# Performance work log

Hardware: AMD Instinct MI355X
Metric: run time of the kernel (lower is better)

## Reference

```python
"""Hybrid bidirectional encoder layer (Hymba-style parallel head groups).

One combined input projection feeds two token mixers that read the same
pre-RMSNormed input:
  A) differential attention (4 heads, two softmax maps per head, learned lambda)
  B) windowed grouped-query attention (8 q heads / 2 kv heads, +-128 window,
     learned per-head sink logit), evaluated in banded 128-query blocks.
Both mixers use QK RMS-norm and a shared T5 relative-position bias table
(32 bidirectional log-spaced buckets, one column per attention head).
Their outputs are concatenated and sent through one output projection.
The channel mixer is a gated MLP with a centred depthwise conv (width 3)
on the gate branch before SiLU.

Inputs : x_prompt (BATCH, SEQ, D_MODEL), x_sample (DEC_BATCH, DEC_SEQ, D_MODEL)
Outputs: (y_prompt (BATCH, SEQ, D_MODEL), y_sample (DEC_BATCH, DEC_SEQ, D_MODEL))
"""
import math
import jax, jax.numpy as jnp
from jax import lax

D_MODEL = 1024
BATCH = 8
SEQ = 2048
DEPTH = 1
DEC_BATCH = 16
DEC_SEQ = 2048

HEAD_DIM = 64
DIFF_HEADS = 4
WIN_HEADS = 8
WIN_KV_HEADS = 2
WIN_GROUP = WIN_HEADS // WIN_KV_HEADS
WINDOW = 128
BLOCK = 128
N_BUCKETS = 32
MAX_DISTANCE = 128
N_BIAS_HEADS = DIFF_HEADS + WIN_HEADS
D_FF = 2816
CONV_WIDTH = 3
EPS = 1e-6
NEG_INF = -1e30

DIFF_QK_W = DIFF_HEADS * 2 * HEAD_DIM
DIFF_V_W = DIFF_HEADS * 2 * HEAD_DIM
WIN_Q_W = WIN_HEADS * HEAD_DIM
WIN_KV_W = WIN_KV_HEADS * HEAD_DIM
D_IN = 2 * DIFF_QK_W + DIFF_V_W + WIN_Q_W + 2 * WIN_KV_W
D_MIX = DIFF_V_W + WIN_Q_W
SPLIT_POINTS = (DIFF_QK_W, 2 * DIFF_QK_W, 2 * DIFF_QK_W + DIFF_V_W,
                2 * DIFF_QK_W + DIFF_V_W + WIN_Q_W,
                2 * DIFF_QK_W + DIFF_V_W + WIN_Q_W + WIN_KV_W)


def rms_norm(x, g):
    xf = x.astype(jnp.float32)
    y = xf * lax.rsqrt(jnp.mean(xf * xf, axis=-1, keepdims=True) + EPS)
    return (y * g.astype(jnp.float32)).astype(x.dtype)


def rel_bucket(rel):
    """T5 bidirectional relative-position bucket; rel = key_pos - query_pos."""
    nb = N_BUCKETS // 2
    max_exact = nb // 2
    ret = jnp.where(rel > 0, nb, 0)
    n = jnp.abs(rel)
    nf = jnp.maximum(n, 1).astype(jnp.float32)
    large = max_exact + (jnp.log(nf / max_exact) / math.log(MAX_DISTANCE / max_exact)
                         * (nb - max_exact)).astype(jnp.int32)
    large = jnp.minimum(large, nb - 1)
    return ret + jnp.where(n < max_exact, n, large)


def diff_attention(q, k, v, bias_table, lam):
    """q,k: (B,S,H,2,D) normed; v: (B,S,H,2D). Dense bidirectional, swept in query blocks."""
    B, S = q.shape[0], q.shape[1]
    nb = S // BLOCK
    scale = HEAD_DIM ** -0.5
    table = bias_table[:, :DIFF_HEADS]
    kpos = jnp.arange(S)
    qb = q.reshape(B, nb, BLOCK, DIFF_HEADS, 2, HEAD_DIM).transpose(1, 0, 2, 3, 4, 5)
    lam32 = lam.astype(jnp.float32)

    def one_block(args):
        n, qblk = args
        qpos = n * BLOCK + jnp.arange(BLOCK)
        bias = table[rel_bucket(kpos[None, :] - qpos[:, None])]
        s = jnp.einsum('bqhmd,bkhmd->bhmqk', qblk, k).astype(jnp.float32) * scale
        s = s + bias.transpose(2, 0, 1)[None, :, None].astype(jnp.float32)
        p = jax.nn.softmax(s, axis=-1)
        a = p[:, :, 0] - lam32 * p[:, :, 1]
        return jnp.einsum('bhqk,bkhe->bqhe', a.astype(v.dtype), v)

    out = lax.map(one_block, (jnp.arange(nb), qb))
    return out.transpose(1, 0, 2, 3, 4).reshape(B, S, DIFF_HEADS, 2 * HEAD_DIM)


def window_attention(q, k, v, bias_table, sink):
    """q: (B,S,HQ,D); k,v: (B,S,HKV,D). Banded blocks, +-WINDOW, sink logit per head."""
    B, S = q.shape[0], q.shape[1]
    nb = S // BLOCK
    scale = HEAD_DIM ** -0.5
    qb = q.reshape(B, nb, BLOCK, WIN_KV_HEADS, WIN_GROUP, HEAD_DIM)

    def band(t):
        tp = jnp.pad(t, ((0, 0), (BLOCK, BLOCK), (0, 0), (0, 0)))
        tp = tp.reshape(B, nb + 2, BLOCK, WIN_KV_HEADS, HEAD_DIM)
        return jnp.concatenate([tp[:, :-2], tp[:, 1:-1], tp[:, 2:]], axis=2)

    kb, vb = band(k), band(v)
    qi = jnp.arange(BLOCK)
    kj = jnp.arange(3 * BLOCK) - BLOCK
    rel = kj[None, :] - qi[:, None]
    bias = bias_table[rel_bucket(rel)][..., DIFF_HEADS:]
    bias = bias.transpose(2, 0, 1).reshape(WIN_KV_HEADS, WIN_GROUP, BLOCK, 3 * BLOCK)
    kpos = jnp.arange(nb)[:, None] * BLOCK + kj[None, :]
    valid = ((jnp.abs(rel) <= WINDOW)[None]
             & (kpos >= 0)[:, None, :] & (kpos < S)[:, None, :])
    s = jnp.einsum('bnqhgd,bnkhd->bnhgqk', qb, kb).astype(jnp.float32) * scale
    s = s + bias[None, None].astype(jnp.float32)
    s = jnp.where(valid[None, :, None, None], s, NEG_INF)
    sink_col = jnp.broadcast_to(
        sink.astype(jnp.float32).reshape(1, 1, WIN_KV_HEADS, WIN_GROUP, 1, 1),
        s.shape[:-1] + (1,))
    p = jax.nn.softmax(jnp.concatenate([s, sink_col], axis=-1), axis=-1)[..., :-1]
    out = jnp.einsum('bnhgqk,bnkhd->bnqhgd', p.astype(v.dtype), vb)
    return out.reshape(B, S, WIN_HEADS * HEAD_DIM)


def dwconv_centered(u, w, b):
    """Depthwise conv over positions, width CONV_WIDTH, centred, zero padded. u: (B,S,C)."""
    S = u.shape[1]
    pad = CONV_WIDTH // 2
    up = jnp.pad(u, ((0, 0), (pad, pad), (0, 0)))
    return sum(up[:, i:i + S] * w[i] for i in range(CONV_WIDTH)) + b


def encoder_layer(x, layer_idx, norm_attn_g, w_in, diff_q_norm_g, diff_k_norm_g,
                  diff_lambda_q1, diff_lambda_k1, diff_lambda_q2, diff_lambda_k2,
                  diff_subln_g, win_q_norm_g, win_k_norm_g, win_sink, rel_bias,
                  w_out, norm_ffn_g, w_gate, w_up, conv_w, conv_b, w_down):
    B, S = x.shape[0], x.shape[1]
    h = rms_norm(x, norm_attn_g)
    proj = h @ w_in
    dq, dk, dv, wq, wk, wv = jnp.split(proj, SPLIT_POINTS, axis=-1)

    dq = rms_norm(dq.reshape(B, S, DIFF_HEADS, 2, HEAD_DIM), diff_q_norm_g)
    dk = rms_norm(dk.reshape(B, S, DIFF_HEADS, 2, HEAD_DIM), diff_k_norm_g)
    dv = dv.reshape(B, S, DIFF_HEADS, 2 * HEAD_DIM)
    lam_init = 0.8 - 0.6 * math.exp(-0.3 * layer_idx)
    lam = (jnp.exp(jnp.sum(diff_lambda_q1.astype(jnp.float32) * diff_lambda_k1.astype(jnp.float32)))
           - jnp.exp(jnp.sum(diff_lambda_q2.astype(jnp.float32) * diff_lambda_k2.astype(jnp.float32)))
           + lam_init)
    o_a = diff_attention(dq, dk, dv, rel_bias, lam)
    o_a = (rms_norm(o_a, diff_subln_g) * (1.0 - lam_init)).reshape(B, S, DIFF_V_W)

    wq = rms_norm(wq.reshape(B, S, WIN_HEADS, HEAD_DIM), win_q_norm_g)
    wk = rms_norm(wk.reshape(B, S, WIN_KV_HEADS, HEAD_DIM), win_k_norm_g)
    wv = wv.reshape(B, S, WIN_KV_HEADS, HEAD_DIM)
    o_b = window_attention(wq, wk, wv, rel_bias, win_sink)

    x = x + jnp.concatenate([o_a, o_b], axis=-1) @ w_out

    h = rms_norm(x, norm_ffn_g)
    u = dwconv_centered(h @ w_gate, conv_w, conv_b)
    x = x + (jax.nn.silu(u) * (h @ w_up)) @ w_down
    return x


def setup_inputs(seed: int = 0) -> dict:
    key = jax.random.key(seed)
    ks = jax.random.split(key, 22)
    f32 = jnp.float32

    def nrm(k, shape, scale):
        return jax.random.normal(k, shape, f32) * scale

    def gain(k, shape):
        return 1.0 + 0.05 * jax.random.normal(k, shape, f32)

    return {
        'x_prompt': nrm(ks[0], (BATCH, SEQ, D_MODEL), 1.0),
        'x_sample': nrm(ks[1], (DEC_BATCH, DEC_SEQ, D_MODEL), 1.0),
        'norm_attn_g': gain(ks[2], (DEPTH, D_MODEL)),
        'w_in': nrm(ks[3], (DEPTH, D_MODEL, D_IN), D_MODEL ** -0.5),
        'diff_q_norm_g': gain(ks[4], (DEPTH, HEAD_DIM)),
        'diff_k_norm_g': gain(ks[5], (DEPTH, HEAD_DIM)),
        'diff_lambda_q1': nrm(ks[6], (DEPTH, HEAD_DIM), 0.1),
        'diff_lambda_k1': nrm(ks[7], (DEPTH, HEAD_DIM), 0.1),
        'diff_lambda_q2': nrm(ks[8], (DEPTH, HEAD_DIM), 0.1),
        'diff_lambda_k2': nrm(ks[9], (DEPTH, HEAD_DIM), 0.1),
        'diff_subln_g': gain(ks[10], (DEPTH, 2 * HEAD_DIM)),
        'win_q_norm_g': gain(ks[11], (DEPTH, HEAD_DIM)),
        'win_k_norm_g': gain(ks[12], (DEPTH, HEAD_DIM)),
        'win_sink': nrm(ks[13], (DEPTH, WIN_HEADS), 0.5),
        'rel_bias': nrm(ks[14], (N_BUCKETS, N_BIAS_HEADS), 0.5),
        'w_out': nrm(ks[15], (DEPTH, D_MIX, D_MODEL), D_MIX ** -0.5),
        'norm_ffn_g': gain(ks[16], (DEPTH, D_MODEL)),
        'w_gate': nrm(ks[17], (DEPTH, D_MODEL, D_FF), D_MODEL ** -0.5),
        'w_up': nrm(ks[18], (DEPTH, D_MODEL, D_FF), D_MODEL ** -0.5),
        'conv_w': nrm(ks[19], (DEPTH, CONV_WIDTH, D_FF), CONV_WIDTH ** -0.5),
        'conv_b': nrm(ks[20], (DEPTH, D_FF), 0.02),
        'w_down': nrm(ks[21], (DEPTH, D_FF, D_MODEL), D_FF ** -0.5),
    }


def reference(x_prompt, x_sample, norm_attn_g, w_in, diff_q_norm_g, diff_k_norm_g,
              diff_lambda_q1, diff_lambda_k1, diff_lambda_q2, diff_lambda_k2,
              diff_subln_g, win_q_norm_g, win_k_norm_g, win_sink, rel_bias,
              w_out, norm_ffn_g, w_gate, w_up, conv_w, conv_b, w_down):
    def run(x):
        for l in range(DEPTH):
            x = encoder_layer(
                x, l, norm_attn_g[l], w_in[l], diff_q_norm_g[l], diff_k_norm_g[l],
                diff_lambda_q1[l], diff_lambda_k1[l], diff_lambda_q2[l], diff_lambda_k2[l],
                diff_subln_g[l], win_q_norm_g[l], win_k_norm_g[l], win_sink[l], rel_bias,
                w_out[l], norm_ffn_g[l], w_gate[l], w_up[l], conv_w[l], conv_b[l], w_down[l])
        return x

    y_prompt = run(x_prompt)
    y_sample = run(x_sample)
    return (y_prompt, y_sample)
```

## Files before the change

kernel.hip:

```cpp
#include <hip/hip_runtime.h>
#include <hip/hip_bf16.h>
#include <cstdio>
#include <cstdint>

#ifndef MK_N_LAUNCHES
#define MK_N_LAUNCHES 1
#endif

#define LAS __attribute__((address_space(3)))
#define GAS __attribute__((address_space(1)))
typedef unsigned short bf16_t;
typedef short bf16x8 __attribute__((ext_vector_type(8)));
typedef short s16x4 __attribute__((ext_vector_type(4)));
typedef float f32x2 __attribute__((ext_vector_type(2)));
typedef float f32x4 __attribute__((ext_vector_type(4)));
typedef float f32x16 __attribute__((ext_vector_type(16)));
typedef unsigned u32x2 __attribute__((ext_vector_type(2)));
typedef unsigned u32x4 __attribute__((ext_vector_type(4)));
typedef __bf16 bf16x2_t __attribute__((ext_vector_type(2)));

constexpr int DM = 1024, SEQ = 2048, NSEQ = 24, NTOK = NSEQ * SEQ, TOK_P = 8 * SEQ;
constexpr int DIN = 2304, DFF = 2816;
constexpr int C_DQ = 0, C_DK = 512, C_DV = 1024, C_WQ = 1536, C_WK = 2048, C_WV = 2176;
constexpr int NBH = 12;
constexpr float EPS = 1e-6f, LOG2E = 1.4426950408889634f, QSCALE = 0.125f * LOG2E;
constexpr float LAM_INIT = 0.2f;
constexpr int NWAVES = 8;

__device__ __forceinline__ unsigned cvtpk(float lo, float hi) { f32x2 v = {lo, hi}; bf16x2_t b = __builtin_convertvector(v, bf16x2_t); return __builtin_bit_cast(unsigned, b); }
__device__ __forceinline__ u32x4 pack8(f32x4 a, f32x4 b) { u32x4 w; w.x = cvtpk(a[0], a[1]); w.y = cvtpk(a[2], a[3]); w.z = cvtpk(b[0], b[1]); w.w = cvtpk(b[2], b[3]); return w; }
__device__ __forceinline__ float dot4(f32x4 a) { return (a[0] * a[0] + a[1] * a[1]) + (a[2] * a[2] + a[3] * a[3]); }

__device__ __forceinline__ unsigned q4(float a, float b, float c, float d) {
    const unsigned ua = __float_as_uint(a + 12582912.0f), ub = __float_as_uint(b + 12582912.0f), uc = __float_as_uint(c + 12582912.0f), ud = __float_as_uint(d + 12582912.0f);
    return (ua & 0xffu) | ((ub & 0xffu) << 8) | ((uc & 0xffu) << 16) | (ud << 24);
}
namespace pg8 {
constexpr int BM = 256, BK = 64, HALF = 128, HTB = HALF * BK * 2, STAGE_BYTES = 8 * HTB, NXCD = 8, WGM = 8;
__host__ __device__ __forceinline__ int lds_byte(int r, int c) { const int st = (r >> 4) * 2 + (c >> 5), rr = r & 15, cc = c & 31, ob = rr * 64 + cc * 2; return st * 1024 + (ob ^ (((ob >> 9) & 1) << 5)); }
__host__ __device__ __forceinline__ void stage_rc(int b, int& R, int& C) { const int st = b / 1024, sb = b % 1024, swz = sb ^ (((sb >> 9) & 1) << 5); R = (st >> 1) * 16 + swz / 64; C = (st & 1) * 32 + (swz % 64) / 2; }
__host__ __device__ __forceinline__ int perm32(int rho) { const int n = rho >> 4, i = rho & 15; return 8 * (i >> 2) + 4 * n + (i & 3); }

typedef int v4i32_t __attribute__((ext_vector_type(4)));
struct Unit { int pm, pn; };
struct Gemm { const bf16_t* A; const bf16_t* Bt; int K; int arows; };

struct StaticOrder {
    int nM, nN, nwg, G, c, rev;
    __device__ void init(int nM_, int nN_, int G_, int c_, int rev_ = 0) { nM = nM_; nN = nN_; nwg = nM * nN; G = G_; c = c_; rev = rev_; }
    __device__ bool next(int i, Unit& u) const {
        const int nr = (nwg - c + G - 1) / G; if (i >= nr) return false;
// ... 124 lines not shown
#pragma unroll
        for (int ai = 0; ai < 2; ++ai)
#pragma unroll
            for (int m = 0; m < 4; ++m) { const int rl = ai * HALF + wr * 64 + m * 16 + fr; const float inv = xl[2048 + rl];
                signed char* qp = x1q + (size_t)(rowbase + rl) * DM + col0;
#pragma unroll
                for (int bj = 0; bj < 2; ++bj) { const f32x4 b0 = acc[ai][bj][m][0] * inv, b1 = acc[ai][bj][m][1] * inv;
                    u32x2 o; o.x = q4(b0[0], b0[1], b0[2], b0[3]); o.y = q4(b1[0], b1[1], b1[2], b1[3]);
                    *(u32x2*)(qp + 32 * bj) = o; } }
    }
};

__device__ __forceinline__ float dpp8(float x) { return __builtin_bit_cast(float, __builtin_amdgcn_mov_dpp(__builtin_bit_cast(int, x), 0x128, 0xf, 0xf, true)); }
struct EpiDown {
    static constexpr bool PERM = true;
    const bf16_t* __restrict__ x1b; float* __restrict__ out;
    __device__ __forceinline__ void pre(const Unit&, int, int) const {}
    __device__ __forceinline__ void operator()(const f32x4 (&acc)[2][2][4][2], const Unit& u, int wr, int wc, int fr, int fq, int lane) const {
        const int col0 = u.pn * BM + wc * 32 + 8 * fq; const bool hi8 = (fr & 8) != 0;
        u32x4 w[2][4][2];
#pragma unroll
        for (int ai = 0; ai < 2; ++ai)
#pragma unroll
            for (int m = 0; m < 4; ++m) { const size_t off = (size_t)(u.pm * BM + ai * HALF + wr * 64 + m * 16 + fr) * DM + col0;
#pragma unroll
                for (int bj = 0; bj < 2; ++bj) w[ai][m][bj] = *(const u32x4*)(x1b + off + bj * HALF); }
#pragma unroll
        for (int ai = 0; ai < 2; ++ai)
#pragma unroll
            for (int m = 0; m < 4; ++m) { const size_t off = (size_t)(u.pm * BM + ai * HALF + wr * 64 + m * 16 + fr) * DM + col0;
#pragma unroll
                for (int bj = 0; bj < 2; ++bj) { const u32x4 ww = w[ai][m][bj];
                    f32x4 r0, r1;
                    r0[0] = __uint_as_float(ww.x << 16); r0[1] = __uint_as_float(ww.x & 0xffff0000u); r0[2] = __uint_as_float(ww.y << 16); r0[3] = __uint_as_float(ww.y & 0xffff0000u);
                    r1[0] = __uint_as_float(ww.z << 16); r1[1] = __uint_as_float(ww.z & 0xffff0000u); r1[2] = __uint_as_float(ww.w << 16); r1[3] = __uint_as_float(ww.w & 0xffff0000u);
                    const f32x4 q0 = r0 + acc[ai][bj][m][0], q1 = r1 + acc[ai][bj][m][1];
                    f32x4 qx; qx[0] = dpp8(q1[0]); qx[1] = dpp8(q1[1]); qx[2] = dpp8(q1[2]); qx[3] = dpp8(q1[3]);
                    const long d1 = hi8 ? (long)(4 - 8 * DM) : 0, d2 = hi8 ? 0 : (long)(4 + 8 * DM);
                    *(f32x4*)(out + off + bj * HALF + d1) = hi8 ? qx : q0; *(f32x4*)(out + off + bj * HALF + d2) = hi8 ? q0 : qx; } }
    }
};

template <int CTRL> __device__ __forceinline__ float dppz(float x) { return __builtin_bit_cast(float, __builtin_amdgcn_update_dpp(0, __builtin_bit_cast(int, x), CTRL, 0xf, 0xf, true)); }
struct EpiFfn {
    static constexpr bool PERM = true;
    bf16_t* act; const float* fa; const float* swm; const float* cw; const float* cb; LAS float* xl;
    __device__ __forceinline__ void pre(const Unit& u, int wid, int lane_) const {
        int lane = lane_; asm volatile("" : "+v"(lane));
        const int tok0 = 254 * u.pm - 1;
        if (wid >= 4) { int tok = tok0 + 64 * (wid - 4) + lane; tok = tok < 0 ? 0 : (tok > NTOK - 1 ? NTOK - 1 : tok);
            __builtin_amdgcn_global_load_lds((const unsigned*)(fa + tok), (LAS unsigned*)((LAS char*)xl + 4096 + (wid - 4) * 256), 4, 0, 0); }
        if (wid == 2) __builtin_amdgcn_global_load_lds((const unsigned*)(swm + u.pn * 256 + lane * 4), (LAS unsigned*)((LAS char*)xl + 5120), 16, 0, 0);
        if (wid < 2) { const float* src = (wid == 0 ? (lane < 32 ? cw : cw + DFF) : (lane < 32 ? cw + 2 * DFF : cb)) + u.pn * 128 + (lane & 31) * 4;
            __builtin_amdgcn_global_load_lds((const unsigned*)src, (LAS unsigned*)((LAS char*)xl + 20480 + wid * 1024), 16, 0, 0); }
    }
    template <int AI, int M, bool MASK>
    __device__ __forceinline__ void conv_rows(const f32x4 (&acc)[2][2][4][2], const f32x4 (&w0)[2], const f32x4 (&w1)[2], const f32x4 (&w2)[2], const f32x4 (&bb)[2],
                                              int tok, int rl, int G, int xc, int fr, int ch0) const {
        const bool pcut = MASK && (tok & (SEQ - 1)) == 0, ncut = MASK && (tok & (SEQ - 1)) == SEQ - 1;
        f32x4 r0, r1;
#pragma unroll
        for (int n = 0; n < 2; ++n) { f32x4 res;
            f32x4 ex = (f32x4){0.f, 0.f, 0.f, 0.f};
            if (M == 0) { if (G > 0) ex = *(const LAS f32x4*)(xl + (2 * (G - 1) + 1) * 128 + xc + 4 * n); ex = fr == 0 ? ex : (f32x4){0.f, 0.f, 0.f, 0.f}; }
            if (M == 3) { if (G < 3) ex = *(const LAS f32x4*)(xl + (2 * (G + 1)) * 128 + xc + 4 * n); ex = fr == 15 ? ex : (f32x4){0.f, 0.f, 0.f, 0.f}; }
#pragma unroll
            for (int i = 0; i < 4; ++i) {
                const float own = acc[AI][0][M][n][i];
                float pr = dppz<0x111>(own);
                pr += (M > 0) ? dppz<0x10F>(acc[AI][0][M > 0 ? M - 1 : 0][n][i]) : ex[i];
                float nx = dppz<0x101>(own);
                nx += (M < 3) ? dppz<0x11F>(acc[AI][0][M < 3 ? M + 1 : 3][n][i]) : ex[i];
                if (MASK) { pr = pcut ? 0.f : pr; nx = ncut ? 0.f : nx; }
                const float uc = fmaf(w0[n][i], pr, fmaf(w1[n][i], own, fmaf(w2[n][i], nx, bb[n][i])));
                const float sg = uc * __builtin_amdgcn_rcpf(1.0f + __builtin_amdgcn_exp2f(-LOG2E * uc));
                res[i] = sg * acc[AI][1][M][n][i];
            }
            if (n == 0) r0 = res; else r1 = res; }
        if (rl != 0 && rl != 255 && tok < NTOK) *(u32x4*)(act + (size_t)tok * DFF + ch0) = pack8(r0, r1);
    }
    __device__ __forceinline__ void operator()(f32x4 (&acc)[2][2][4][2], const Unit& u, int wr, int wc, int fr, int fq, int lane) const {
        const int ch0 = u.pn * 128 + wc * 32 + 8 * fq;
        const int tok0 = 254 * u.pm - 1;
        int fql = fq; asm volatile("" : "+v"(fql));
        const int xc = wc * 32 + 8 * fql;
        f32x4 su[2];
#pragma unroll
        for (int n = 0; n < 2; ++n) su[n] = *(const LAS f32x4*)(xl + 1280 + 128 + xc + 4 * n) * (1.0f / 127.0f);
#pragma unroll
        for (int ai = 0; ai < 2; ++ai)
#pragma unroll
            for (int m = 0; m < 4; ++m) { const float rs = xl[1024 + ai * HALF + wr * 64 + m * 16 + fr];
#pragma unroll
                for (int n = 0; n < 2; ++n) { const f32x4 rsu = su[n] * rs;
// ... 4 lines not shown
            if (fr == 0) { *(LAS f32x4*)(xl + (2 * G) * 128 + xc) = acc[ai][0][0][0]; *(LAS f32x4*)(xl + (2 * G) * 128 + xc + 4) = acc[ai][0][0][1]; }
            if (fr == 15) { *(LAS f32x4*)(xl + (2 * G + 1) * 128 + xc) = acc[ai][0][3][0]; *(LAS f32x4*)(xl + (2 * G + 1) * 128 + xc + 4) = acc[ai][0][3][1]; } }
        asm volatile("s_waitcnt lgkmcnt(0)" ::: "memory"); __builtin_amdgcn_s_barrier(); asm volatile("" ::: "memory"); __builtin_amdgcn_sched_barrier(0);
        f32x4 w0[2], w1[2], w2[2], bb[2];
#pragma unroll
        for (int n = 0; n < 2; ++n) { const LAS float* wl = xl + 5120 + xc + 4 * n; const f32x4 sgc = *(const LAS f32x4*)(xl + 1280 + xc + 4 * n) * (1.0f / 127.0f);
            w0[n] = *(const LAS f32x4*)(wl) * sgc; w1[n] = *(const LAS f32x4*)(wl + 128) * sgc; w2[n] = *(const LAS f32x4*)(wl + 256) * sgc; bb[n] = *(const LAS f32x4*)(wl + 384); }
#define FFN_ROWS(AI, M) do { const int tb_ = tok0 + AI * HALF + wr * 64 + M * 16; const int G_ = 2 * AI + wr; \
        conv_rows<AI, M, true>(acc, w0, w1, w2, bb, tb_ + fr, AI * HALF + wr * 64 + M * 16 + fr, G_, xc, fr, ch0); \
        if ((M) & 1) __builtin_amdgcn_sched_barrier(0); } while (0)
        FFN_ROWS(0, 0); FFN_ROWS(0, 1); FFN_ROWS(0, 2); FFN_ROWS(0, 3); FFN_ROWS(1, 0); FFN_ROWS(1, 1); FFN_ROWS(1, 2); FFN_ROWS(1, 3);
#undef FFN_ROWS
    }
};

template <class Epi, class Sched, bool ALIGN_EPI = true, bool SP2 = true, bool I8 = false>
__device__ __forceinline__ void gemm_phase(LAS unsigned char* lds, const Gemm g, const Sched& S, const Epi& E) {
    const int tid = threadIdx.x, wid = __builtin_amdgcn_readfirstlane(tid >> 6), lane = tid & 63, wr = wid >> 2, wc = wid & 3, fr = lane & 15, fq = lane >> 4;
    const int K = g.K, nt = K / BK;
    unsigned voffA[2], voffB[2];
#pragma unroll
    for (int i = 0; i < 2; ++i) { int R, C; stage_rc(tid * 16 + i * 8192, R, C); const int Rb = Epi::PERM ? ((R & ~31) + perm32(R & 31)) : R;
        voffA[i] = (unsigned)(R * K + C) * 2u; voffB[i] = (unsigned)(Rb * K + C) * 2u; }
    const size_t kstep = (size_t)(BK * 2);
    const size_t hstep = (size_t)HALF * K * 2;
    const size_t tstepB = 2 * hstep;
    const size_t tstepA = (size_t)g.arows * K * 2;
    const unsigned ldsw = (unsigned)wid * 1024u;
    const int aoff = lds_byte(wr * 64 + fr, fq * 8), boff = lds_byte(wc * 32 + fr, fq * 8);
#define PG8_SA(b, h) (((b) * 2 + (h)) * HTB)
#define PG8_SB(b, h) ((4 + (b) * 2 + (h)) * HTB)
#define PG8_STAGE(bufoff, gbase, voff) do { _Pragma("unroll") for (int _i = 0; _i < 2; ++_i) \
        __builtin_amdgcn_global_load_lds((const unsigned*)((const char*)(gbase) + (voff)[_i]), (LAS unsigned*)(lds + (bufoff) + ldsw + _i * 8192), 16, 0, 0); } while (0)
#define PG8_LDA(dst, b, h) do { _Pragma("unroll") for (int m = 0; m < 4; ++m) _Pragma("unroll") for (int k = 0; k < 2; ++k) dst[m][k] = *(const LAS bf16x8*)(lds + PG8_SA(b, h) + aoff + m * 2048 + k * 1024); } while (0)
#define PG8_LDB(dst, b, h) do { _Pragma("unroll") for (int n = 0; n < 2; ++n) _Pragma("unroll") for (int k = 0; k < 2; ++k) dst[n][k] = *(const LAS bf16x8*)(lds + PG8_SB(b, h) + boff + n * 2048 + k * 1024); } while (0)
#define PG8_MMA(ai, bj, At, Bt) do { __builtin_amdgcn_s_setprio(1); _Pragma("unroll") for (int m = 0; m < 4; ++m) _Pragma("unroll") for (int n = 0; n < 2; ++n) _Pragma("unroll") for (int k = 0; k < 2; ++k) \
        { if constexpr (I8) acc[ai][bj][m][n] = __builtin_bit_cast(f32x4, __builtin_amdgcn_mfma_i32_16x16x64_i8(__builtin_bit_cast(v4i32_t, Bt[n][k]), __builtin_bit_cast(v4i32_t, At[m][k]), __builtin_bit_cast(v4i32_t, acc[ai][bj][m][n]), 0, 0, 0)); \
          else acc[ai][bj][m][n] = __builtin_amdgcn_mfma_f32_16x16x32_bf16(Bt[n][k], At[m][k], acc[ai][bj][m][n], 0, 0, 0); } __builtin_amdgcn_s_setprio(0); } while (0)
#define PG8_WAIT_V(n) asm volatile("s_waitcnt vmcnt(" #n ")" ::: "memory")
#define PG8_WAIT_L(n) asm volatile("s_waitcnt lgkmcnt(" #n ")" ::: "memory")
#define PG8_BAR __builtin_amdgcn_s_barrier()
#define PG8_SCHED __builtin_amdgcn_sched_barrier(0)
    Unit cur, nxt; int ui = 0;
    if (!S.next(0, cur)) return;
    f32x4 acc[2][2][4][2];
#pragma unroll
    for (int a = 0; a < 2; ++a)
#pragma unroll
        for (int b = 0; b < 2; ++b)
#pragma unroll
            for (int m = 0; m < 4; ++m)
#pragma unroll
                for (int n = 0; n < 2; ++n) acc[a][b][m][n] = (f32x4){0.f, 0.f, 0.f, 0.f};
    bf16x8 At[4][2], B0[2][2], B1[2][2];
    const char* cA = (const char*)g.A + (size_t)cur.pm * tstepA; const char* cB = (const char*)g.Bt + (size_t)cur.pn * tstepB;
    if constexpr (SP2) {
        PG8_STAGE(PG8_SB(0, 0), cB, voffB); PG8_STAGE(PG8_SB(0, 1), cB + hstep, voffB); PG8_STAGE(PG8_SA(0, 0), cA, voffA); PG8_STAGE(PG8_SA(0, 1), cA + hstep, voffA);
        if (wr == 1) PG8_BAR;
        PG8_WAIT_V(2); PG8_BAR;
// ... 444 lines not shown
        asm volatile("s_waitcnt lgkmcnt(0)" ::: "memory");
    }
    asm volatile("s_waitcnt lgkmcnt(0)" ::: "memory"); __syncthreads();
}
#undef SBAR
#undef KSW
}

constexpr size_t MiB = 1u << 20;
constexpr size_t WS_CTL = 0, CTL_ZERO_BYTES = 64 * 1024;
constexpr size_t WS_W1 = 1 * MiB;
constexpr size_t WS_W2 = WS_W1 + (size_t)DIN * DM * 2;
constexpr size_t WS_W3 = WS_W2 + (size_t)DM * DM * 2;
constexpr size_t WS_W4 = WS_W3 + (size_t)2 * DFF * DM * 2;
constexpr size_t WS_XS = 24 * MiB;
constexpr int CW_P3CNT = 4480;
constexpr size_t WS_FA = 26 * MiB;
constexpr size_t WS_FX = 26 * MiB + 512 * 1024;
constexpr int CW_WMAX1 = 13824, CW_W1CNT = 16200;
constexpr int CW_WMAX = 8192;
constexpr size_t WS_PROJ = 28 * MiB;
constexpr size_t WS_OB = 244 * MiB;
constexpr size_t WS_XQ = 340 * MiB;
constexpr size_t WS_X1Q = 340 * MiB;
constexpr size_t WS_X1B = 388 * MiB;
constexpr size_t WS_ACT = 28 * MiB;
constexpr size_t WS_END = WS_X1B + (size_t)NTOK * DM * 2;
static_assert(WS_W4 + (size_t)DM * DFF * 2 <= WS_XS && WS_XS + (size_t)NTOK * 32 <= WS_FA && WS_FA + (size_t)NTOK * 4 <= WS_FX && WS_FX + (size_t)NTOK * 4 <= WS_PROJ, "d_ws map");
static_assert(WS_PROJ + (size_t)NTOK * DIN * 2 <= WS_OB && WS_OB + (size_t)NTOK * DM * 2 <= WS_XQ && WS_XQ + (size_t)NTOK * DM <= WS_X1B && WS_ACT + (size_t)NTOK * DFF * 2 <= WS_X1Q - 4096, "d_ws map");
static_assert(CW_WMAX + 2 * DFF <= CW_WMAX1 && CW_WMAX1 + DIN <= CW_W1CNT && CW_W1CNT * 4 < CTL_ZERO_BYTES && 1024 + 3456 <= CW_P3CNT && CW_P3CNT + 192 <= CW_WMAX, "d_ws map");
constexpr int CW_BAR = 1024, XCD_BAR_WORDS_C = 3456;

constexpr int RING_BYTES = 131072, EPX_OFF = RING_BYTES, LDS_BYTES = 163840, MISC_OFF = LDS_BYTES - 512;
static_assert(att::D_END <= MISC_OFF && att::W_END <= MISC_OFF && EPX_OFF + 22528 <= MISC_OFF, "LDS map");

typedef GAS unsigned gu32;
#define RLX_AGENT __ATOMIC_RELAXED, __HIP_MEMORY_SCOPE_AGENT
#define LDS_WAIT() asm volatile("s_waitcnt lgkmcnt(0)" ::: "memory")

#define XB_TMO      128
#define XB_XCNT(j)  (256  + 64 * (j))
#define XB_XSUB(j)  (1280 + 64 * (j))
#define XB_XGEN(j)  (2304 + 64 * (j))
#define XB_TOP      3328
#define XB_TOPGEN   3392
// ... 70 lines not shown
    LDS_WAIT(); asm volatile("" ::: "memory");
    const int c = lane & 7;
#pragma unroll
    for (int j = 0; j < 4; ++j) { const int n = (lane >> 3) + 8 * j; const LAS float* s = scr + (8 * c) * 33 + n;
        u32x4 o; o.x = pk2(s[0 * 33], s[1 * 33]); o.y = pk2(s[2 * 33], s[3 * 33]); o.z = pk2(s[4 * 33], s[5 * 33]); o.w = pk2(s[6 * 33], s[7 * 33]);
        *(u32x4*)(WT + (size_t)(nrow0 + n) * K + k0 + 8 * c) = o; }
    LDS_WAIT(); asm volatile("" ::: "memory");
}

__device__ __forceinline__ void absmax_item(const float* W, int ld, int cbase, int k0, unsigned* wmax, const float* fold, int lane) {
    float wv[32];
#pragma unroll
    for (int i = 0; i < 32; ++i) wv[i] = W[(size_t)(k0 + 2 * i + (lane >> 5)) * ld + cbase + (lane & 31)];
    float m = 0.f;
#pragma unroll
    for (int i = 0; i < 32; ++i) m = __builtin_fmaxf(m, __builtin_fabsf(wv[i] * fold[k0 + 2 * i + (lane >> 5)]));
    m = __builtin_fmaxf(m, __shfl_xor(m, 32));
    if (lane < 32) (void)__hip_atomic_fetch_max(wmax + lane, __float_as_uint(m), __ATOMIC_RELAXED, __HIP_MEMORY_SCOPE_AGENT);
}
__device__ __forceinline__ void quant_item(const float* W, int ld, int cbase, int K, int k0, signed char* WQ, int nrow0, const float* fold, const unsigned* wmax, LAS float* scr, int lane) {
    float wv[32];
#pragma unroll
    for (int i = 0; i < 32; ++i) wv[i] = W[(size_t)(k0 + 2 * i + (lane >> 5)) * ld + cbase + (lane & 31)];
    const float am = __uint_as_float(__hip_atomic_load(wmax + (lane & 31), __ATOMIC_RELAXED, __HIP_MEMORY_SCOPE_AGENT)); const float inv = am > 0.f ? 127.0f / am : 0.f;
#pragma unroll
    for (int i = 0; i < 32; ++i) { const int kk = 2 * i + (lane >> 5); scr[kk * 33 + (lane & 31)] = wv[i] * fold[k0 + kk] * inv; }
    LDS_WAIT(); asm volatile("" ::: "memory");
    const int n = lane >> 1, c = lane & 1; const LAS float* sp = scr + (32 * c) * 33 + n;
    u32x4 o0, o1;
    o0.x = q4(sp[0 * 33], sp[1 * 33], sp[2 * 33], sp[3 * 33]);     o0.y = q4(sp[4 * 33], sp[5 * 33], sp[6 * 33], sp[7 * 33]);
    o0.z = q4(sp[8 * 33], sp[9 * 33], sp[10 * 33], sp[11 * 33]);   o0.w = q4(sp[12 * 33], sp[13 * 33], sp[14 * 33], sp[15 * 33]);
    o1.x = q4(sp[16 * 33], sp[17 * 33], sp[18 * 33], sp[19 * 33]); o1.y = q4(sp[20 * 33], sp[21 * 33], sp[22 * 33], sp[23 * 33]);
    o1.z = q4(sp[24 * 33], sp[25 * 33], sp[26 * 33], sp[27 * 33]); o1.w = q4(sp[28 * 33], sp[29 * 33], sp[30 * 33], sp[31 * 33]);
    u32x4* dst = (u32x4*)(WQ + (size_t)(nrow0 + n) * K + k0 + 32 * c);
    dst[0] = o0; dst[1] = o1;
    LDS_WAIT(); asm volatile("" ::: "memory");
}

struct Args { const float* in[22]; float* out; unsigned char* ws; int ph_lo, ph_hi, li, pad; };

__global__ void __launch_bounds__(NWAVES * 64, 2) hymba_fwd(Args args) {
    extern __shared__ __attribute__((aligned(16))) unsigned char lds_raw[];
    LAS unsigned char* lds = (LAS unsigned char*)lds_raw;
    volatile LAS unsigned* MISC = (volatile LAS unsigned*)(lds + MISC_OFF);
    const int tid = threadIdx.x, lane = tid & 63, wave = __builtin_amdgcn_readfirstlane(tid >> 6);
    const int G = gridDim.x; const int bx = blockIdx.x; const int vcu = (G % 8 == 0) ? (bx % 8) * (G / 8) + bx / 8 : bx;
    unsigned char* ws = args.ws;
    unsigned* ctl = (unsigned*)(ws + WS_CTL);
// ... 17 lines not shown
    if (IN(0)) {
        LAS float* scr = (LAS float*)(lds + wave * 16384);
        const int gw = vcu * NWAVES + wave, NGW = G * NWAVES;
        constexpr int I1 = (DM / 64) * (DIN / 32), I2 = (DM / 64) * (DM / 32), I3 = (DM / 64) * (2 * DFF / 32), I4 = (DFF / 64) * (DM / 32);
        for (int it = gw; it < I1 + I2 + I3 + I4; it += NGW) {
            int r = it;
            if (r < I1) { const int nblk = DIN / 32, kb = r / nblk, nb = r % nblk, n0 = 32 * nb, pn = n0 >> 8, p = n0 & 255, bj = p >> 7, wc = (p & 127) >> 5;
                absmax_item(args.in[3], DIN, 256 * pn + 64 * wc + 32 * bj, 64 * kb, ctl + CW_WMAX1 + n0, args.in[2], lane);
                asm volatile("s_waitcnt vmcnt(0)" ::: "memory"); if (lane == 0) (void)__hip_atomic_fetch_add(ctl + CW_W1CNT, 1u, __ATOMIC_RELAXED, __HIP_MEMORY_SCOPE_AGENT); continue; } r -= I1;
            if (r < I2) { const int nblk = DM / 32, kb = r / nblk, nb = r % nblk;
                const int n0 = 32 * nb, pn = n0 >> 8, p = n0 & 255, bj = p >> 7, wc = (p & 127) >> 5;
                transpose_item(args.in[15], DM, 256 * pn + 64 * wc + 32 * bj, DM, 64 * kb, W2, n0, args.in[10], 127, 1.0f - LAM_INIT, 512, scr, lane); continue; } r -= I2;
            if (r < I3) { const int nblk = 2 * DFF / 32, kb = r / nblk, nb = r % nblk, n0 = 32 * nb, pn = n0 >> 8, p = n0 & 255, bj = p >> 7, e0 = p & 127;
                absmax_item(bj ? args.in[18] : args.in[17], DFF, 128 * pn + e0, 64 * kb, ctl + CW_WMAX + n0, args.in[16], lane); continue; } r -= I3;
            { const int nblk = DM / 32, kb = r / nblk, nb = r % nblk;
                transpose_item(args.in[21], DM, 32 * nb, DFF, 64 * kb, W4, 32 * nb, nullptr, 0, 1.f, 0, scr, lane); }
        }
        for (int m = gw; m < NTOK; m += 4 * NGW) {
            f32x4 v[4][4]; float ss[4]; int mr[4];
#pragma unroll
            for (int q = 0; q < 4; ++q) { int mm = m + q * NGW; mr[q] = mm; if (mm >= NTOK) mm = m;
                const float* xr = mm < TOK_P ? xp + (size_t)mm * DM : xs + (size_t)(mm - TOK_P) * DM;
#pragma unroll
                for (int j = 0; j < 4; ++j) v[q][j] = __builtin_nontemporal_load((const f32x4*)xr + 64 * j + lane); }
#pragma unroll
            for (int q = 0; q < 4; ++q) { ss[q] = 0.f;
#pragma unroll
                for (int j = 0; j < 4; ++j) ss[q] += dot4(v[q][j]); }
#pragma unroll
            for (int o = 1; o < 64; o <<= 1) {
#pragma unroll
// ... 18 lines not shown
            }
        }
        { unsigned sp = 0; while (__builtin_amdgcn_readfirstlane(__hip_atomic_load(ctl + CW_W1CNT, __ATOMIC_RELAXED, __HIP_MEMORY_SCOPE_AGENT)) < (unsigned)I1) { __builtin_amdgcn_s_sleep(2); if (++sp > (1u << 22)) break; }
          __builtin_amdgcn_fence(__ATOMIC_ACQUIRE, "agent"); }
        for (int r = gw; r < I1; r += NGW) { const int nblk = DIN / 32, kb = r / nblk, nb = r % nblk, n0 = 32 * nb, pn = n0 >> 8, p = n0 & 255, bj = p >> 7, wc = (p & 127) >> 5;
            quant_item(args.in[3], DIN, 256 * pn + 64 * wc + 32 * bj, DM, 64 * kb, W1Q, n0, args.in[2], ctl + CW_WMAX1 + n0, scr, lane); }
        if (BOTH(0)) GRID_BAR();
    }

    if (IN(1)) {
        pg8::Gemm g{(const bf16_t*)XQ, (const bf16_t*)W1Q, DM / 2, 256}; pg8::StaticOrder S; S.init(NTOK / 256, DIN / 256, G, bx);
        { LAS float* gl = (LAS float*)(lds + EPX_OFF);
          if (tid < 256) { const int v = tid >> 6, d = tid & 63; gl[tid] = (v == 0 ? args.in[4] : v == 1 ? args.in[5] : v == 2 ? args.in[11] : args.in[12])[d]; }
          LDS_WAIT(); __syncthreads(); }
        pg8::EpiProj E{PROJ, (const LAS float*)(lds + EPX_OFF), FX, (const float*)(ctl + CW_WMAX1)};
        pg8::gemm_phase<pg8::EpiProj, pg8::StaticOrder, true, true, true>(lds, g, S, E);
        if (BOTH(1)) GRID_BAR();
    }

    if (IN(2)) {
        if (wave == 0) {
            const float a = args.in[6][lane] * args.in[7][lane], b2 = args.in[8][lane] * args.in[9][lane];
            const float sa = wave_sum(a), sb = wave_sum(b2);
            if (lane == 0) ((LAS float*)(lds + MISC_OFF))[16] = __expf(sa) - __expf(sb) + LAM_INIT;
        }
        LDS_WAIT(); __syncthreads();
        const float lam = ((const LAS float*)(lds + MISC_OFF))[16];
        const int per = (768 + G - 1) / G;
#ifndef NO_DIFF
        for (int i = 0; i < per; ++i) { const int u = vcu * per + i; if (u < 768) { const int bh = u >> 3, qb = u & 7;
            att::diff_unit(bh >> 2, bh & 3, qb, PROJ, OB, (LAS char*)lds, lam, args.in[14]); } }
// ... 1 lines not shown
#ifndef NO_WIN
        for (int i = 0; i < per; ++i) { const int u = vcu * per + i; if (u < 768) { const int bk = u >> 4, qb = u & 15;
            att::win_unit(bk >> 1, bk & 1, qb, PROJ, OB, (LAS char*)lds, args.in[14], args.in[13]); } }
#endif
        if (BOTH(2)) GRID_BAR();
    }

    if (IN(3)) {
        pg8::Gemm g{OB, W2, DM, 256}; pg8::StaticOrder S; S.init(NTOK / 256, DM / 256, G, bx);
        {
            LAS float* scr = (LAS float*)(lds + wave * 16384);
            const int gw = vcu * NWAVES + wave, NGW = G * NWAVES;
            constexpr int I3 = (DM / 64) * (2 * DFF / 32);
            for (int r = gw; r < I3; r += NGW) { const int nblk = 2 * DFF / 32, kb = r / nblk, nb = r % nblk, n0 = 32 * nb, pn = n0 >> 8, p = n0 & 255, bj = p >> 7, e0 = p & 127;
                quant_item(bj ? args.in[18] : args.in[17], DFF, 128 * pn + e0, DM, 64 * kb, (signed char*)(ws + WS_W3), n0, args.in[16], ctl + CW_WMAX + n0, scr, lane); }
            __syncthreads();
        }
        pg8::EpiOut E{xp, xs, X1B, (LAS float*)(lds + EPX_OFF), (signed char*)(ws + WS_X1Q), (float*)(ws + WS_FA), (float*)(ws + WS_XS), ctl + CW_P3CNT};
        pg8::gemm_phase<pg8::EpiOut, pg8::StaticOrder>(lds, g, S, E);
        if (BOTH(3)) GRID_BAR();
    }

    if (IN(4)) {
        signed char* W3Q = (signed char*)(ws + WS_W3); signed char* X1Q = (signed char*)(ws + WS_X1Q); float* FA = (float*)(ws + WS_FA);
        pg8::Gemm g{(const bf16_t*)(X1Q - DM), (const bf16_t*)W3Q, DM / 2, 254}; pg8::StaticOrder S; S.init(194, 2 * DFF / 256, G, bx);
        pg8::EpiFfn E{ACT, FA, (const float*)(ctl + CW_WMAX), args.in[19], args.in[20], (LAS float*)(lds + EPX_OFF)};
        pg8::gemm_phase<pg8::EpiFfn, pg8::StaticOrder, true, true, true>(lds, g, S, E);
        if (BOTH(4)) GRID_BAR();
    }

    if (IN(5)) {
        pg8::Gemm g{ACT, W4, DFF, 256}; pg8::StaticOrder S; S.init(NTOK / 256, DM / 256, G, bx, 1);
        pg8::EpiDown E{X1B, args.out};
        pg8::gemm_phase<pg8::EpiDown, pg8::StaticOrder>(lds, g, S, E);
    }
#undef IN
#undef BOTH
#undef GRID_BAR
}

extern "C" void kernel_launch(void* const* d_in, const int* in_sizes, int n_in, void* d_out, int out_size, void* d_ws, size_t ws_size, hipStream_t stream) {
    static int grid = 0;
    if (grid == 0) {
        if (n_in != 22 || in_sizes[0] != TOK_P * DM || in_sizes[1] != (NTOK - TOK_P) * DM || out_size != NTOK * DM || ws_size < WS_END) {
            fprintf(stderr, "kernel_launch: shape mismatch (n_in %d, in0 %d, in1 %d, out %d, ws %zu; need ws >= %zu)\n", n_in, n_in > 0 ? in_sizes[0] : -1, n_in > 1 ? in_sizes[1] : -1, out_size, ws_size, (size_t)WS_END); grid = -1; return; }
        int dev = 0, cus = 0;
        if (hipGetDevice(&dev) != hipSuccess || hipDeviceGetAttribute(&cus, hipDeviceAttributeMultiprocessorCount, dev) != hipSuccess) { fprintf(stderr, "kernel_launch: device query failed\n"); grid = -1; return; }
        if (hipFuncSetAttribute((const void*)hymba_fwd, hipFuncAttributeMaxDynamicSharedMemorySize, LDS_BYTES) != hipSuccess) { fprintf(stderr, "kernel_launch: hipFuncSetAttribute failed\n"); grid = -1; return; }
        int per_cu = 0;
// ... 25 lines not shown
```

Measured before the change: 1.330 ms.

## Run down-projection GEMM in FP8 with scaled MFMA and per-column weight scales

The FFN activation is now written as FP8 (scaled by a constant) instead of bf16. The down-projection weight is absmax-scanned and quantised to FP8 per output column. The down GEMM then uses the 16x16x128 f8f6f4 scaled MFMA over half the byte-K, and the epilogue rescales by the column scales. This halves activation and weight traffic for the largest GEMM and doubles MFMA throughput, at the cost of FP8 accuracy loss, extra quantisation work in phase 3, and reliance on inline asm.

Measured after the change: 1.248 ms. 6.1% less time.

```diff
diff --git a/kernel.hip b/kernel.hip
--- a/kernel.hip
+++ b/kernel.hip
@@ -35,6 +35,13 @@
     const unsigned ua = __float_as_uint(a + 12582912.0f), ub = __float_as_uint(b + 12582912.0f), uc = __float_as_uint(c + 12582912.0f), ud = __float_as_uint(d + 12582912.0f);
     return (ua & 0xffu) | ((ub & 0xffu) << 8) | ((uc & 0xffu) << 16) | (ud << 24);
 }
+__device__ __forceinline__ unsigned f8x4(float a, float b, float c, float d) {
+    int w = 0;
+    w = __builtin_amdgcn_cvt_pk_fp8_f32(__builtin_amdgcn_fmed3f(a, -448.f, 448.f), __builtin_amdgcn_fmed3f(b, -448.f, 448.f), w, false);
+    w = __builtin_amdgcn_cvt_pk_fp8_f32(__builtin_amdgcn_fmed3f(c, -448.f, 448.f), __builtin_amdgcn_fmed3f(d, -448.f, 448.f), w, true);
+    return (unsigned)w;
+}
+constexpr float ACT8_SCALE = 8.0f, W8_TOP = 224.0f;
 namespace pg8 {
 constexpr int BM = 256, BK = 64, HALF = 128, HTB = HALF * BK * 2, STAGE_BYTES = 8 * HTB, NXCD = 8, WGM = 8;
 __host__ __device__ __forceinline__ int lds_byte(int r, int c) { const int st = (r >> 4) * 2 + (c >> 5), rr = r & 15, cc = c & 31, ob = rr * 64 + cc * 2; return st * 1024 + (ob ^ (((ob >> 9) & 1) << 5)); }
@@ -189,37 +196,41 @@
 __device__ __forceinline__ float dpp8(float x) { return __builtin_bit_cast(float, __builtin_amdgcn_mov_dpp(__builtin_bit_cast(int, x), 0x128, 0xf, 0xf, true)); }
 struct EpiDown {
     static constexpr bool PERM = true;
-    const bf16_t* __restrict__ x1b; float* __restrict__ out;
+    const bf16_t* __restrict__ x1b; float* __restrict__ out; const float* __restrict__ wmx;
     __device__ __forceinline__ void pre(const Unit&, int, int) const {}
     __device__ __forceinline__ void operator()(const f32x4 (&acc)[2][2][4][2], const Unit& u, int wr, int wc, int fr, int fq, int lane) const {
+        asm volatile("" : "+v"(fr), "+v"(fq));
         const int col0 = u.pn * BM + wc * 32 + 8 * fq; const bool hi8 = (fr & 8) != 0;
-        u32x4 w[2][4][2];
-#pragma unroll
-        for (int ai = 0; ai < 2; ++ai)
+        f32x4 cs[2][2];
+#pragma unroll
+        for (int bj = 0; bj < 2; ++bj)
+#pragma unroll
+            for (int n = 0; n < 2; ++n) cs[bj][n] = *(const f32x4*)(wmx + col0 + bj * HALF + 4 * n) * (1.0f / (W8_TOP * ACT8_SCALE));
+#pragma unroll
+        for (int ai = 0; ai < 2; ++ai) {
+            u32x4 w[4][2];
 #pragma unroll
             for (int m = 0; m < 4; ++m) { const size_t off = (size_t)(u.pm * BM + ai * HALF + wr * 64 + m * 16 + fr) * DM + col0;
 #pragma unroll
-                for (int bj = 0; bj < 2; ++bj) w[ai][m][bj] = *(const u32x4*)(x1b + off + bj * HALF); }
-#pragma unroll
-        for (int ai = 0; ai < 2; ++ai)
+                for (int bj = 0; bj < 2; ++bj) w[m][bj] = *(const u32x4*)(x1b + off + bj * HALF); }
 #pragma unroll
             for (int m = 0; m < 4; ++m) { const size_t off = (size_t)(u.pm * BM + ai * HALF + wr * 64 + m * 16 + fr) * DM + col0;
 #pragma unroll
-                for (int bj = 0; bj < 2; ++bj) { const u32x4 ww = w[ai][m][bj];
+                for (int bj = 0; bj < 2; ++bj) { const u32x4 ww = w[m][bj];
                     f32x4 r0, r1;
                     r0[0] = __uint_as_float(ww.x << 16); r0[1] = __uint_as_float(ww.x & 0xffff0000u); r0[2] = __uint_as_float(ww.y << 16); r0[3] = __uint_as_float(ww.y & 0xffff0000u);
                     r1[0] = __uint_as_float(ww.z << 16); r1[1] = __uint_as_float(ww.z & 0xffff0000u); r1[2] = __uint_as_float(ww.w << 16); r1[3] = __uint_as_float(ww.w & 0xffff0000u);
-                    const f32x4 q0 = r0 + acc[ai][bj][m][0], q1 = r1 + acc[ai][bj][m][1];
+                    const f32x4 q0 = r0 + acc[ai][bj][m][0] * cs[bj][0], q1 = r1 + acc[ai][bj][m][1] * cs[bj][1];
                     f32x4 qx; qx[0] = dpp8(q1[0]); qx[1] = dpp8(q1[1]); qx[2] = dpp8(q1[2]); qx[3] = dpp8(q1[3]);
                     const long d1 = hi8 ? (long)(4 - 8 * DM) : 0, d2 = hi8 ? 0 : (long)(4 + 8 * DM);
-                    *(f32x4*)(out + off + bj * HALF + d1) = hi8 ? qx : q0; *(f32x4*)(out + off + bj * HALF + d2) = hi8 ? q0 : qx; } }
+                    *(f32x4*)(out + off + bj * HALF + d1) = hi8 ? qx : q0; *(f32x4*)(out + off + bj * HALF + d2) = hi8 ? q0 : qx; } } }
     }
 };
 
 template <int CTRL> __device__ __forceinline__ float dppz(float x) { return __builtin_bit_cast(float, __builtin_amdgcn_update_dpp(0, __builtin_bit_cast(int, x), CTRL, 0xf, 0xf, true)); }
 struct EpiFfn {
     static constexpr bool PERM = true;
-    bf16_t* act; const float* fa; const float* swm; const float* cw; const float* cb; LAS float* xl;
+    unsigned char* act; const float* fa; const float* swm; const float* cw; const float* cb; LAS float* xl;
     __device__ __forceinline__ void pre(const Unit& u, int wid, int lane_) const {
         int lane = lane_; asm volatile("" : "+v"(lane));
         const int tok0 = 254 * u.pm - 1;
@@ -249,10 +260,10 @@
                 if (MASK) { pr = pcut ? 0.f : pr; nx = ncut ? 0.f : nx; }
                 const float uc = fmaf(w0[n][i], pr, fmaf(w1[n][i], own, fmaf(w2[n][i], nx, bb[n][i])));
                 const float sg = uc * __builtin_amdgcn_rcpf(1.0f + __builtin_amdgcn_exp2f(-LOG2E * uc));
-                res[i] = sg * acc[AI][1][M][n][i];
+                res[i] = sg * acc[AI][1][M][n][i] * ACT8_SCALE;
             }
             if (n == 0) r0 = res; else r1 = res; }
-        if (rl != 0 && rl != 255 && tok < NTOK) *(u32x4*)(act + (size_t)tok * DFF + ch0) = pack8(r0, r1);
+        if (rl != 0 && rl != 255 && tok < NTOK) { u32x2 o; o.x = f8x4(r0[0], r0[1], r0[2], r0[3]); o.y = f8x4(r1[0], r1[1], r1[2], r1[3]); *(u32x2*)(act + (size_t)tok * DFF + ch0) = o; }
     }
     __device__ __forceinline__ void operator()(f32x4 (&acc)[2][2][4][2], const Unit& u, int wr, int wc, int fr, int fq, int lane) const {
         const int ch0 = u.pn * 128 + wc * 32 + 8 * fq;
@@ -287,7 +298,8 @@
     }
 };
 
-template <class Epi, class Sched, bool ALIGN_EPI = true, bool SP2 = true, bool I8 = false>
+typedef int v8i32_t __attribute__((ext_vector_type(8)));
+template <class Epi, class Sched, bool ALIGN_EPI = true, bool SP2 = true, int QM = 0>
 __device__ __forceinline__ void gemm_phase(LAS unsigned char* lds, const Gemm g, const Sched& S, const Epi& E) {
     const int tid = threadIdx.x, wid = __builtin_amdgcn_readfirstlane(tid >> 6), lane = tid & 63, wr = wid >> 2, wc = wid & 3, fr = lane & 15, fq = lane >> 4;
     const int K = g.K, nt = K / BK;
@@ -307,8 +319,12 @@
         __builtin_amdgcn_global_load_lds((const unsigned*)((const char*)(gbase) + (voff)[_i]), (LAS unsigned*)(lds + (bufoff) + ldsw + _i * 8192), 16, 0, 0); } while (0)
 #define PG8_LDA(dst, b, h) do { _Pragma("unroll") for (int m = 0; m < 4; ++m) _Pragma("unroll") for (int k = 0; k < 2; ++k) dst[m][k] = *(const LAS bf16x8*)(lds + PG8_SA(b, h) + aoff + m * 2048 + k * 1024); } while (0)
 #define PG8_LDB(dst, b, h) do { _Pragma("unroll") for (int n = 0; n < 2; ++n) _Pragma("unroll") for (int k = 0; k < 2; ++k) dst[n][k] = *(const LAS bf16x8*)(lds + PG8_SB(b, h) + boff + n * 2048 + k * 1024); } while (0)
-#define PG8_MMA(ai, bj, At, Bt) do { __builtin_amdgcn_s_setprio(1); _Pragma("unroll") for (int m = 0; m < 4; ++m) _Pragma("unroll") for (int n = 0; n < 2; ++n) _Pragma("unroll") for (int k = 0; k < 2; ++k) \
-        { if constexpr (I8) acc[ai][bj][m][n] = __builtin_bit_cast(f32x4, __builtin_amdgcn_mfma_i32_16x16x64_i8(__builtin_bit_cast(v4i32_t, Bt[n][k]), __builtin_bit_cast(v4i32_t, At[m][k]), __builtin_bit_cast(v4i32_t, acc[ai][bj][m][n]), 0, 0, 0)); \
+#define PG8_MMA(ai, bj, At, Bt) do { __builtin_amdgcn_s_setprio(1); \
+    if constexpr (QM == 2) { _Pragma("unroll") for (int m = 0; m < 4; ++m) _Pragma("unroll") for (int n = 0; n < 2; ++n) { \
+        const v8i32_t b8_ = __builtin_shufflevector(__builtin_bit_cast(v4i32_t, Bt[n][0]), __builtin_bit_cast(v4i32_t, Bt[n][1]), 0, 1, 2, 3, 4, 5, 6, 7), a8_ = __builtin_shufflevector(__builtin_bit_cast(v4i32_t, At[m][0]), __builtin_bit_cast(v4i32_t, At[m][1]), 0, 1, 2, 3, 4, 5, 6, 7); \
+        asm volatile("v_mfma_scale_f32_16x16x128_f8f6f4 %0, %1, %2, %0, %3, %3 op_sel_hi:[0,0,0]" : "+v"(acc[ai][bj][m][n]) : "v"(b8_), "v"(a8_), "v"(one8)); } } \
+    else _Pragma("unroll") for (int m = 0; m < 4; ++m) _Pragma("unroll") for (int n = 0; n < 2; ++n) _Pragma("unroll") for (int k = 0; k < 2; ++k) \
+        { if constexpr (QM == 1) acc[ai][bj][m][n] = __builtin_bit_cast(f32x4, __builtin_amdgcn_mfma_i32_16x16x64_i8(__builtin_bit_cast(v4i32_t, Bt[n][k]), __builtin_bit_cast(v4i32_t, At[m][k]), __builtin_bit_cast(v4i32_t, acc[ai][bj][m][n]), 0, 0, 0)); \
           else acc[ai][bj][m][n] = __builtin_amdgcn_mfma_f32_16x16x32_bf16(Bt[n][k], At[m][k], acc[ai][bj][m][n], 0, 0, 0); } __builtin_amdgcn_s_setprio(0); } while (0)
 #define PG8_WAIT_V(n) asm volatile("s_waitcnt vmcnt(" #n ")" ::: "memory")
 #define PG8_WAIT_L(n) asm volatile("s_waitcnt lgkmcnt(" #n ")" ::: "memory")
@@ -316,6 +332,7 @@
 #define PG8_SCHED __builtin_amdgcn_sched_barrier(0)
     Unit cur, nxt; int ui = 0;
     if (!S.next(0, cur)) return;
+    const int one8 = 0x7f7f7f7f;
     f32x4 acc[2][2][4][2];
 #pragma unroll
     for (int a = 0; a < 2; ++a)
@@ -790,6 +807,7 @@
 constexpr size_t WS_W3 = WS_W2 + (size_t)DM * DM * 2;
 constexpr size_t WS_W4 = WS_W3 + (size_t)2 * DFF * DM * 2;
 constexpr size_t WS_XS = 24 * MiB;
+constexpr int CW_WMAX4 = 5120;
 constexpr int CW_P3CNT = 4480;
 constexpr size_t WS_FA = 26 * MiB;
 constexpr size_t WS_FX = 26 * MiB + 512 * 1024;
@@ -804,7 +822,7 @@
 constexpr size_t WS_END = WS_X1B + (size_t)NTOK * DM * 2;
 static_assert(WS_W4 + (size_t)DM * DFF * 2 <= WS_XS && WS_XS + (size_t)NTOK * 32 <= WS_FA && WS_FA + (size_t)NTOK * 4 <= WS_FX && WS_FX + (size_t)NTOK * 4 <= WS_PROJ, "d_ws map");
 static_assert(WS_PROJ + (size_t)NTOK * DIN * 2 <= WS_OB && WS_OB + (size_t)NTOK * DM * 2 <= WS_XQ && WS_XQ + (size_t)NTOK * DM <= WS_X1B && WS_ACT + (size_t)NTOK * DFF * 2 <= WS_X1Q - 4096, "d_ws map");
-static_assert(CW_WMAX + 2 * DFF <= CW_WMAX1 && CW_WMAX1 + DIN <= CW_W1CNT && CW_W1CNT * 4 < CTL_ZERO_BYTES && 1024 + 3456 <= CW_P3CNT && CW_P3CNT + 192 <= CW_WMAX, "d_ws map");
+static_assert(CW_WMAX + 2 * DFF <= CW_WMAX1 && CW_WMAX1 + DIN <= CW_W1CNT && CW_W1CNT * 4 < CTL_ZERO_BYTES && 1024 + 3456 <= CW_P3CNT && CW_P3CNT + 192 <= CW_WMAX4 && CW_WMAX4 + DM <= CW_WMAX, "d_ws map");
 constexpr int CW_BAR = 1024, XCD_BAR_WORDS_C = 3456;
 
 constexpr int RING_BYTES = 131072, EPX_OFF = RING_BYTES, LDS_BYTES = 163840, MISC_OFF = LDS_BYTES - 512;
@@ -905,7 +923,7 @@
     for (int i = 0; i < 32; ++i) wv[i] = W[(size_t)(k0 + 2 * i + (lane >> 5)) * ld + cbase + (lane & 31)];
     float m = 0.f;
 #pragma unroll
-    for (int i = 0; i < 32; ++i) m = __builtin_fmaxf(m, __builtin_fabsf(wv[i] * fold[k0 + 2 * i + (lane >> 5)]));
+    for (int i = 0; i < 32; ++i) m = __builtin_fmaxf(m, __builtin_fabsf(wv[i] * (fold ? fold[k0 + 2 * i + (lane >> 5)] : 1.f)));
     m = __builtin_fmaxf(m, __shfl_xor(m, 32));
     if (lane < 32) (void)__hip_atomic_fetch_max(wmax + lane, __float_as_uint(m), __ATOMIC_RELAXED, __HIP_MEMORY_SCOPE_AGENT);
 }
@@ -923,6 +941,25 @@
     o0.z = q4(sp[8 * 33], sp[9 * 33], sp[10 * 33], sp[11 * 33]);   o0.w = q4(sp[12 * 33], sp[13 * 33], sp[14 * 33], sp[15 * 33]);
     o1.x = q4(sp[16 * 33], sp[17 * 33], sp[18 * 33], sp[19 * 33]); o1.y = q4(sp[20 * 33], sp[21 * 33], sp[22 * 33], sp[23 * 33]);
     o1.z = q4(sp[24 * 33], sp[25 * 33], sp[26 * 33], sp[27 * 33]); o1.w = q4(sp[28 * 33], sp[29 * 33], sp[30 * 33], sp[31 * 33]);
+    u32x4* dst = (u32x4*)(WQ + (size_t)(nrow0 + n) * K + k0 + 32 * c);
+    dst[0] = o0; dst[1] = o1;
+    LDS_WAIT(); asm volatile("" ::: "memory");
+}
+
+__device__ __forceinline__ void quantf8_item(const float* W, int ld, int cbase, int K, int k0, unsigned char* WQ, int nrow0, const unsigned* wmax, LAS float* scr, int lane) {
+    float wv[32];
+#pragma unroll
+    for (int i = 0; i < 32; ++i) wv[i] = W[(size_t)(k0 + 2 * i + (lane >> 5)) * ld + cbase + (lane & 31)];
+    const float am = __uint_as_float(__hip_atomic_load(wmax + (lane & 31), __ATOMIC_RELAXED, __HIP_MEMORY_SCOPE_AGENT)); const float inv = am > 0.f ? W8_TOP / am : 0.f;
+#pragma unroll
+    for (int i = 0; i < 32; ++i) { const int kk = 2 * i + (lane >> 5); scr[kk * 33 + (lane & 31)] = wv[i] * inv; }
+    LDS_WAIT(); asm volatile("" ::: "memory");
+    const int n = lane >> 1, c = lane & 1; const LAS float* sp = scr + (32 * c) * 33 + n;
+    u32x4 o0, o1;
+    o0.x = f8x4(sp[0 * 33], sp[1 * 33], sp[2 * 33], sp[3 * 33]);     o0.y = f8x4(sp[4 * 33], sp[5 * 33], sp[6 * 33], sp[7 * 33]);
+    o0.z = f8x4(sp[8 * 33], sp[9 * 33], sp[10 * 33], sp[11 * 33]);   o0.w = f8x4(sp[12 * 33], sp[13 * 33], sp[14 * 33], sp[15 * 33]);
+    o1.x = f8x4(sp[16 * 33], sp[17 * 33], sp[18 * 33], sp[19 * 33]); o1.y = f8x4(sp[20 * 33], sp[21 * 33], sp[22 * 33], sp[23 * 33]);
+    o1.z = f8x4(sp[24 * 33], sp[25 * 33], sp[26 * 33], sp[27 * 33]); o1.w = f8x4(sp[28 * 33], sp[29 * 33], sp[30 * 33], sp[31 * 33]);
     u32x4* dst = (u32x4*)(WQ + (size_t)(nrow0 + n) * K + k0 + 32 * c);
     dst[0] = o0; dst[1] = o1;
     LDS_WAIT(); asm volatile("" ::: "memory");
@@ -970,7 +1007,7 @@
             if (r < I3) { const int nblk = 2 * DFF / 32, kb = r / nblk, nb = r % nblk, n0 = 32 * nb, pn = n0 >> 8, p = n0 & 255, bj = p >> 7, e0 = p & 127;
                 absmax_item(bj ? args.in[18] : args.in[17], DFF, 128 * pn + e0, 64 * kb, ctl + CW_WMAX + n0, args.in[16], lane); continue; } r -= I3;
             { const int nblk = DM / 32, kb = r / nblk, nb = r % nblk;
-                transpose_item(args.in[21], DM, 32 * nb, DFF, 64 * kb, W4, 32 * nb, nullptr, 0, 1.f, 0, scr, lane); }
+                absmax_item(args.in[21], DM, 32 * nb, 64 * kb, ctl + CW_WMAX4 + 32 * nb, nullptr, lane); }
         }
         for (int m = gw; m < NTOK; m += 4 * NGW) {
             f32x4 v[4][4]; float ss[4]; int mr[4];
@@ -1019,7 +1056,7 @@
           if (tid < 256) { const int v = tid >> 6, d = tid & 63; gl[tid] = (v == 0 ? args.in[4] : v == 1 ? args.in[5] : v == 2 ? args.in[11] : args.in[12])[d]; }
           LDS_WAIT(); __syncthreads(); }
         pg8::EpiProj E{PROJ, (const LAS float*)(lds + EPX_OFF), FX, (const float*)(ctl + CW_WMAX1)};
-        pg8::gemm_phase<pg8::EpiProj, pg8::StaticOrder, true, true, true>(lds, g, S, E);
+        pg8::gemm_phase<pg8::EpiProj, pg8::StaticOrder, true, true, 1>(lds, g, S, E);
         if (BOTH(1)) GRID_BAR();
     }
 
@@ -1051,6 +1088,9 @@
             constexpr int I3 = (DM / 64) * (2 * DFF / 32);
             for (int r = gw; r < I3; r += NGW) { const int nblk = 2 * DFF / 32, kb = r / nblk, nb = r % nblk, n0 = 32 * nb, pn = n0 >> 8, p = n0 & 255, bj = p >> 7, e0 = p & 127;
                 quant_item(bj ? args.in[18] : args.in[17], DFF, 128 * pn + e0, DM, 64 * kb, (signed char*)(ws + WS_W3), n0, args.in[16], ctl + CW_WMAX + n0, scr, lane); }
+            constexpr int I4 = (DFF / 64) * (DM / 32);
+            for (int r = gw; r < I4; r += NGW) { const int nblk = DM / 32, kb = r / nblk, nb = r % nblk;
+                quantf8_item(args.in[21], DM, 32 * nb, DFF, 64 * kb, (unsigned char*)(ws + WS_W4), 32 * nb, ctl + CW_WMAX4 + 32 * nb, scr, lane); }
             __syncthreads();
         }
         pg8::EpiOut E{xp, xs, X1B, (LAS float*)(lds + EPX_OFF), (signed char*)(ws + WS_X1Q), (float*)(ws + WS_FA), (float*)(ws + WS_XS), ctl + CW_P3CNT};
@@ -1061,15 +1101,15 @@
     if (IN(4)) {
         signed char* W3Q = (signed char*)(ws + WS_W3); signed char* X1Q = (signed char*)(ws + WS_X1Q); float* FA = (float*)(ws + WS_FA);
         pg8::Gemm g{(const bf16_t*)(X1Q - DM), (const bf16_t*)W3Q, DM / 2, 254}; pg8::StaticOrder S; S.init(194, 2 * DFF / 256, G, bx);
-        pg8::EpiFfn E{ACT, FA, (const float*)(ctl + CW_WMAX), args.in[19], args.in[20], (LAS float*)(lds + EPX_OFF)};
-        pg8::gemm_phase<pg8::EpiFfn, pg8::StaticOrder, true, true, true>(lds, g, S, E);
+        pg8::EpiFfn E{(unsigned char*)ACT, FA, (const float*)(ctl + CW_WMAX), args.in[19], args.in[20], (LAS float*)(lds + EPX_OFF)};
+        pg8::gemm_phase<pg8::EpiFfn, pg8::StaticOrder, true, true, 1>(lds, g, S, E);
         if (BOTH(4)) GRID_BAR();
     }
 
     if (IN(5)) {
-        pg8::Gemm g{ACT, W4, DFF, 256}; pg8::StaticOrder S; S.init(NTOK / 256, DM / 256, G, bx, 1);
-        pg8::EpiDown E{X1B, args.out};
-        pg8::gemm_phase<pg8::EpiDown, pg8::StaticOrder>(lds, g, S, E);
+        pg8::Gemm g{ACT, W4, DFF / 2, 256}; pg8::StaticOrder S; S.init(NTOK / 256, DM / 256, G, bx, 1);
+        pg8::EpiDown E{X1B, args.out, (const float*)(ctl + CW_WMAX4)};
+        pg8::gemm_phase<pg8::EpiDown, pg8::StaticOrder, true, true, 2>(lds, g, S, E);
     }
 #undef IN
 #undef BOTH
```
